# Optimization experiments

Measured on AMD Instinct MI355X. Metric: run time of the kernel, lower is better.

The kernel has to match this reference:

```python
import jax
import jax.numpy as jnp
from jax import lax

D_MODEL = 1024
BATCH = 2
SEQ = 16384
DEPTH = 2

GRID_W = 64
CTX_LEN = 256
Q_BLOCK = 128
WINDOW = 128
ROPE_BASE = 10000.0
EPS = 1e-6
NEG_INF = -1e30

MLA_HEADS = 8
MLA_NOPE = 64
MLA_ROPE = 32
MLA_V = 64
MLA_Q_RANK = 256
MLA_KV_RANK = 256

GQA_HEADS = 8
GQA_KV_HEADS = 2
GQA_DIM = 64

WIN_HEADS = 8
WIN_KV_HEADS = 2
WIN_DIM = 64

CONV_CH = 512
CONV_K = 3

AB_MIX = MLA_HEADS * MLA_V + GQA_HEADS * GQA_DIM
AB_SPLIT = (MLA_Q_RANK, MLA_KV_RANK, MLA_ROPE,
            GQA_HEADS * GQA_DIM, GQA_KV_HEADS * GQA_DIM, GQA_KV_HEADS * GQA_DIM,
            AB_MIX)
AB_IN = sum(AB_SPLIT)
CD_MIX = WIN_HEADS * WIN_DIM + CONV_CH
CD_SPLIT = (WIN_HEADS * WIN_DIM, WIN_KV_HEADS * WIN_DIM, WIN_KV_HEADS * WIN_DIM,
            CONV_CH, CONV_CH, CONV_CH, CD_MIX)
CD_IN = sum(CD_SPLIT)


def rmsnorm(x, gain=None):
    xf = x.astype(jnp.float32)
    y = xf * lax.rsqrt(jnp.mean(xf * xf, axis=-1, keepdims=True) + EPS)
    if gain is not None:
        y = y * gain.astype(jnp.float32)
    return y.astype(x.dtype)


def adaln(x, mod):
    shift, scale, gate = jnp.split(mod, 3, axis=-1)
    return rmsnorm(x) * (1.0 + scale) + shift, gate


def split_cols(t, sizes):
    out, off = [], 0
    for n in sizes:
        out.append(t[..., off:off + n])
        off += n
    return out


def grid_positions(n):
    rows = n // GRID_W
    row = jnp.repeat(jnp.arange(rows, dtype=jnp.float32), GRID_W)
    col = jnp.tile(jnp.arange(GRID_W, dtype=jnp.float32), rows)
    return row, col


def rope_1d(x, pos):
    half = x.shape[-1] // 2
    inv = ROPE_BASE ** (-jnp.arange(half, dtype=jnp.float32) / half)
    ang = pos[:, None] * inv[None, :]
    cos = jnp.cos(ang)[:, None, :].astype(x.dtype)
    sin = jnp.sin(ang)[:, None, :].astype(x.dtype)
    x1, x2 = x[..., :half], x[..., half:]
    return jnp.concatenate([x1 * cos - x2 * sin, x2 * cos + x1 * sin], axis=-1)


def axial_rope(x, row, col):
    half = x.shape[-1] // 2
    return jnp.concatenate([rope_1d(x[..., :half], row), rope_1d(x[..., half:], col)], axis=-1)


def rope_tail(x, rot_dim, row, col):
    return jnp.concatenate([x[..., :-rot_dim], axial_rope(x[..., -rot_dim:], row, col)], axis=-1)


def ctx_attention(q, k, v, sink=None):
    b, l, h, d = q.shape
    hk = k.shape[2]
    g = h // hk
    qg = q.reshape(b, l, hk, g, d)
    s = jnp.einsum('bqkgd,bnkd->bkgqn', qg, k, preferred_element_type=jnp.float32) * (d ** -0.5)
    if sink is not None:
        sk = jnp.broadcast_to(sink.reshape(hk, g).astype(jnp.float32)[None, :, :, None, None], (b, hk, g, l, 1))
        p = jax.nn.softmax(jnp.concatenate([s, sk], axis=-1), axis=-1)[..., :l]
    else:
        p = jax.nn.softmax(s, axis=-1)
    o = jnp.einsum('bkgqn,bnkd->bqkgd', p.astype(v.dtype), v)
    return o.reshape(b, l, h, v.shape[-1])


def joint_dense_attention(q, k, v, kc, vc):
    b, s, h, d = q.shape
    hk = k.shape[2]
    g = h // hk
    nb = s // Q_BLOCK
    kk = jnp.concatenate([kc, k], axis=1)
    vv = jnp.concatenate([vc, v], axis=1)
    qb = jnp.moveaxis(q.reshape(b, nb, Q_BLOCK, hk, g, d), 1, 0)

    def block(qi):
        sc = jnp.einsum('bqkgd,bnkd->bkgqn', qi, kk, preferred_element_type=jnp.float32) * (d ** -0.5)
        p = jax.nn.softmax(sc, axis=-1)
        return jnp.einsum('bkgqn,bnkd->bqkgd', p.astype(vv.dtype), vv)

    o = lax.map(block, qb)
    return jnp.moveaxis(o, 0, 1).reshape(b, s, h, v.shape[-1])


def joint_window_attention(q, k, v, kc, vc, sink):
    b, s, h, d = q.shape
    hk = k.shape[2]
    g = h // hk
    nb = s // Q_BLOCK
    l = kc.shape[1]
    pad = ((0, 0), (Q_BLOCK, Q_BLOCK), (0, 0), (0, 0))
    kp, vp = jnp.pad(k, pad), jnp.pad(v, pad)

    def bands(t):
        return jnp.concatenate(
            [t[:, j * Q_BLOCK: j * Q_BLOCK + s].reshape(b, nb, Q_BLOCK, hk, t.shape[-1]) for j in range(3)], axis=2)

    kb = jnp.moveaxis(bands(kp), 1, 0)
    vb = jnp.moveaxis(bands(vp), 1, 0)
    qb = jnp.moveaxis(q.reshape(b, nb, Q_BLOCK, hk, g, d), 1, 0)
    blk = jnp.arange(nb)[:, None, None] * Q_BLOCK
    qpos = blk + jnp.arange(Q_BLOCK)[None, :, None]
    kpos = blk - Q_BLOCK + jnp.arange(3 * Q_BLOCK)[None, None, :]
    mask = (jnp.abs(qpos - kpos) <= WINDOW) & (kpos >= 0) & (kpos < s)
    sink_l = sink.reshape(hk, g).astype(jnp.float32)
    scale = d ** -0.5

    def block(args):
        qi, ki, vi, mi = args
        s_loc = jnp.einsum('bqkgd,bmkd->bkgqm', qi, ki, preferred_element_type=jnp.float32) * scale
        s_loc = jnp.where(mi[None, None, None], s_loc, NEG_INF)
        s_ctx = jnp.einsum('bqkgd,blkd->bkgql', qi, kc, preferred_element_type=jnp.float32) * scale
        s_snk = jnp.broadcast_to(sink_l[None, :, :, None, None], (b, hk, g, Q_BLOCK, 1))
        p = jax.nn.softmax(jnp.concatenate([s_ctx, s_loc, s_snk], axis=-1), axis=-1)
        return (jnp.einsum('bkgql,blkd->bqkgd', p[..., :l].astype(vc.dtype), vc)
                + jnp.einsum('bkgqm,bmkd->bqkgd', p[..., l:l + 3 * Q_BLOCK].astype(vi.dtype), vi))

    o = lax.map(block, (qb, kb, vb, mask))
    return jnp.moveaxis(o, 0, 1).reshape(b, s, h, v.shape[-1])


def short_conv(u, w):
    ch = u.shape[-1]
    return lax.conv_general_dilated(u, w[:, None, :].astype(u.dtype), window_strides=(1,),
                                    padding=((CONV_K // 2, CONV_K // 2),),
                                    dimension_numbers=('NWC', 'WIO', 'NWC'), feature_group_count=ch)


def heads_ab(pp, cq_gain, ckv_gain, w_uq, w_ukv, q_gain, k_gain, qg_gain, kg_gain):
    cq, ckv, kr, gq, gk, gv, gate = split_cols(pp, AB_SPLIT)
    lead = pp.shape[:-1]
    qa = (rmsnorm(cq, cq_gain) @ w_uq).reshape(lead + (MLA_HEADS, MLA_NOPE + MLA_ROPE))
    kv = (rmsnorm(ckv, ckv_gain) @ w_ukv).reshape(lead + (MLA_HEADS, MLA_NOPE + MLA_V))
    kr_h = jnp.broadcast_to(kr[..., None, :], lead + (MLA_HEADS, MLA_ROPE))
    ka = jnp.concatenate([kv[..., :MLA_NOPE], kr_h], axis=-1)
    va = kv[..., MLA_NOPE:]
    qb = rmsnorm(gq.reshape(lead + (GQA_HEADS, GQA_DIM)), qg_gain)
    kb = rmsnorm(gk.reshape(lead + (GQA_KV_HEADS, GQA_DIM)), kg_gain)
    vb = gv.reshape(lead + (GQA_KV_HEADS, GQA_DIM))
    return rmsnorm(qa, q_gain), rmsnorm(ka, k_gain), va, qb, kb, vb, gate


def ab_layer(x, xc, mod, mod_c, w_in, w_out, cq_gain, ckv_gain, w_uq, w_ukv, q_gain, k_gain,
             qg_gain, kg_gain, row, col, update_ctx):
    b, s, _ = x.shape
    h, gate = adaln(x, mod)
    hc, gate_c = adaln(xc, mod_c)
    wts = (cq_gain, ckv_gain, w_uq, w_ukv, q_gain, k_gain, qg_gain, kg_gain)
    qa, ka, va, qb, kb, vb, g = heads_ab(h @ w_in, *wts)
    qac, kac, vac, qbc, kbc, vbc, gc = heads_ab(hc @ w_in, *wts)
    qa, ka = rope_tail(qa, MLA_ROPE, row, col), rope_tail(ka, MLA_ROPE, row, col)
    qb, kb = axial_rope(qb, row, col), axial_rope(kb, row, col)
    oa = joint_dense_attention(qa, ka, va, kac, vac).reshape(b, s, -1)
    ob = joint_dense_attention(qb, kb, vb, kbc, vbc).reshape(b, s, -1)
    mix = jnp.concatenate([oa, ob], axis=-1) * jax.nn.silu(g)
    x = x + gate * (mix @ w_out)
    if update_ctx:
        l = xc.shape[1]
        oac = ctx_attention(qac, kac, vac).reshape(b, l, -1)
        obc = ctx_attention(qbc, kbc, vbc).reshape(b, l, -1)
        mixc = jnp.concatenate([oac, obc], axis=-1) * jax.nn.silu(gc)
        xc = xc + gate_c * (mixc @ w_out)
    return x, xc


def heads_cd(pp, q_gain, k_gain):
    pq, pk, pv, gb, gcc, gh, gate = split_cols(pp, CD_SPLIT)
    lead = pp.shape[:-1]
    q = rmsnorm(pq.reshape(lead + (WIN_HEADS, WIN_DIM)), q_gain)
    k = rmsnorm(pk.reshape(lead + (WIN_KV_HEADS, WIN_DIM)), k_gain)
    v = pv.reshape(lead + (WIN_KV_HEADS, WIN_DIM))
    return q, k, v, gb, gcc, gh, gate


def cd_layer(x, xc, mod, mod_c, w_in, w_out, q_gain, k_gain, sink, conv_w, row, col, update_ctx):
    b, s, _ = x.shape
    h, gate = adaln(x, mod)
    hc, gate_c = adaln(xc, mod_c)
    q, k, v, gb, gcv, gh, g = heads_cd(h @ w_in, q_gain, k_gain)
    qc, kc, vc, gbc, gcvc, ghc, gc = heads_cd(hc @ w_in, q_gain, k_gain)
    q, k = axial_rope(q, row, col), axial_rope(k, row, col)
    oc = joint_window_attention(q, k, v, kc, vc, sink).reshape(b, s, -1)
    od = gb * short_conv(gcv * gh, conv_w)
    mix = jnp.concatenate([oc, od], axis=-1) * jax.nn.silu(g)
    x = x + gate * (mix @ w_out)
    if update_ctx:
        l = xc.shape[1]
        occ = ctx_attention(qc, kc, vc, sink).reshape(b, l, -1)
        odc = gbc * short_conv(gcvc * ghc, conv_w)
        mixc = jnp.concatenate([occ, odc], axis=-1) * jax.nn.silu(gc)
        xc = xc + gate_c * (mixc @ w_out)
    return x, xc


def setup_inputs(seed: int = 0) -> dict:
    key = jax.random.key(seed)
    ks = iter(jax.random.split(key, 32))
    f32 = jnp.float32
    n_ab = (DEPTH + 1) // 2
    n_cd = DEPTH // 2

    def nrm(shape, scale):
        return jax.random.normal(next(ks), shape, f32) * scale

    def gain(shape):
        return 1.0 + 0.1 * jax.random.normal(next(ks), shape, f32)

    return {
        'x': nrm((BATCH, SEQ, D_MODEL), 1.0),
        'c': nrm((BATCH, D_MODEL), 1.0),
        'ctx': nrm((BATCH, CTX_LEN, D_MODEL), 1.0),
        'c_ctx': nrm((D_MODEL,), 1.0),
        'mod_w': nrm((DEPTH, D_MODEL, 3 * D_MODEL), D_MODEL ** -0.5),
        'mod_b': nrm((DEPTH, 3 * D_MODEL), 0.02),
        'ab_w_in': nrm((n_ab, D_MODEL, AB_IN), D_MODEL ** -0.5),
        'ab_w_out': nrm((n_ab, AB_MIX, D_MODEL), AB_MIX ** -0.5),
        'mla_cq_gain': gain((n_ab, MLA_Q_RANK)),
        'mla_ckv_gain': gain((n_ab, MLA_KV_RANK)),
        'mla_w_uq': nrm((n_ab, MLA_Q_RANK, MLA_HEADS * (MLA_NOPE + MLA_ROPE)), MLA_Q_RANK ** -0.5),
        'mla_w_ukv': nrm((n_ab, MLA_KV_RANK, MLA_HEADS * (MLA_NOPE + MLA_V)), MLA_KV_RANK ** -0.5),
        'mla_q_gain': gain((n_ab, MLA_NOPE + MLA_ROPE)),
        'mla_k_gain': gain((n_ab, MLA_NOPE + MLA_ROPE)),
        'gqa_q_gain': gain((n_ab, GQA_DIM)),
        'gqa_k_gain': gain((n_ab, GQA_DIM)),
        'cd_w_in': nrm((n_cd, D_MODEL, CD_IN), D_MODEL ** -0.5),
        'cd_w_out': nrm((n_cd, CD_MIX, D_MODEL), CD_MIX ** -0.5),
        'win_q_gain': gain((n_cd, WIN_DIM)),
        'win_k_gain': gain((n_cd, WIN_DIM)),
        'win_sink': nrm((n_cd, WIN_HEADS), 0.5),
        'conv_w': nrm((n_cd, CONV_K, CONV_CH), CONV_K ** -0.5),
    }


def reference(x, c, ctx, c_ctx, mod_w, mod_b, ab_w_in, ab_w_out, mla_cq_gain, mla_ckv_gain,
              mla_w_uq, mla_w_ukv, mla_q_gain, mla_k_gain, gqa_q_gain, gqa_k_gain,
              cd_w_in, cd_w_out, win_q_gain, win_k_gain, win_sink, conv_w):
    n = x.shape[1]
    row, col = grid_positions(n)
    sc = jax.nn.silu(c)
    scc = jax.nn.silu(c_ctx)
    xc = ctx
# ... rest of the reference not shown
```

## Files before the change

kernel.hip:

```cpp
#include <hip/hip_runtime.h>
#include <hip/hip_cooperative_groups.h>
#include <cstdio>
#include <cstdint>
namespace cg = cooperative_groups;

typedef unsigned short u16;
using bf16x8 = __attribute__((ext_vector_type(8))) short;
using s16x4  = __attribute__((ext_vector_type(4))) short;
using f32x16 = __attribute__((ext_vector_type(16))) float;
using u32x4  = __attribute__((ext_vector_type(4))) unsigned;
using u32x2  = __attribute__((ext_vector_type(2))) unsigned;

constexpr int NB = 2, SEQ = 16384, DM = 1024, CL = 256;
constexpr int NLAT = NB * SEQ;
constexpr int NROW = NLAT + NB * CL;
constexpr int KVLEN = CL + SEQ;
constexpr int KV2LEN = KVLEN + 128;
constexpr int LD_AB = 2432, LD_CD = 3328;
constexpr float EPS = 1e-6f;
constexpr float QS_A = 0.14724461f;
constexpr float QS_B = 0.18033688f;
constexpr float LOG2E = 1.4426950408889634f;

constexpr size_t OFF_MODV      = 0;
// ... 29 lines not shown

struct Params {
  const float *x, *c, *ctx, *c_ctx, *mod_w, *mod_b, *ab_w_in, *ab_w_out, *cq_gain, *ckv_gain, *w_uq, *w_ukv,
      *q_gain, *k_gain, *gq_gain, *gk_gain, *cd_w_in, *cd_w_out, *win_q_gain, *win_k_gain, *win_sink, *conv_w;
  float* out;
  char* ws;
  int ph_lo, ph_hi;
};

#define SBAR() __builtin_amdgcn_sched_barrier(0)
__device__ __forceinline__ int crow(int r, int hi) { return (r & 3) + 8 * (r >> 2) + 4 * hi; }
typedef float f32x2_t __attribute__((ext_vector_type(2)));
typedef __bf16 bf16x2_t __attribute__((ext_vector_type(2)));
__device__ __forceinline__ unsigned cvtpk(float lo, float hi) { f32x2_t v = {lo, hi}; bf16x2_t b = __builtin_convertvector(v, bf16x2_t); return __builtin_bit_cast(unsigned, b); }
__device__ __forceinline__ u16 f2bf(float x) { return (u16)(cvtpk(x, 0.f) & 0xffffu); }
__device__ __forceinline__ float bf2f(u16 x) { return __uint_as_float(((unsigned)x) << 16); }
__device__ __forceinline__ float bflo(unsigned w) { return __uint_as_float(w << 16); }
__device__ __forceinline__ float bfhi(unsigned w) { return __uint_as_float(w & 0xffff0000u); }
__device__ __forceinline__ float wave_sum(float v) {
#pragma unroll
  for (int o = 32; o >= 1; o >>= 1) v += __shfl_xor(v, o);
  return v;
}
__device__ __forceinline__ int opaque_tid() { int t = threadIdx.x; asm volatile("" : "+v"(t)); return t; }
__device__ __forceinline__ float vmaxabs(const float* g, int n) { float m = 0.f; for (int i = 0; i < n; ++i) m = fmaxf(m, fabsf(g[i])); return m; }
__device__ __forceinline__ float silu_f(float g) { return g / (1.f + __expf(-g)); }


__device__ __forceinline__ void gbar(unsigned* cnt, unsigned target) {
  asm volatile("s_waitcnt vmcnt(0)" ::: "memory");
  __syncthreads();
  if (threadIdx.x == 0) {
    __builtin_amdgcn_fence(__ATOMIC_RELEASE, "agent");
    asm volatile("s_waitcnt vmcnt(0)" ::: "memory");
    __hip_atomic_fetch_add(cnt, 1u, __ATOMIC_RELAXED, __HIP_MEMORY_SCOPE_AGENT);
    unsigned sp = 0;
    while (__hip_atomic_load(cnt, __ATOMIC_RELAXED, __HIP_MEMORY_SCOPE_AGENT) < target) { __builtin_amdgcn_s_sleep(1); if (++sp > (1u << 24)) break; }
    __builtin_amdgcn_fence(__ATOMIC_ACQUIRE, "agent");
    asm volatile("s_waitcnt vmcnt(0)" ::: "memory");
  }
  __syncthreads();
}


#define XB_TMO      128
#define XB_XCNT(j)  (256  + 64 * (j))
#define XB_XSUB(j)  (1280 + 64 * (j))
#define XB_XGEN(j)  (2304 + 64 * (j))
#define XB_TOP      3328
#define XB_TOPGEN   3392
#define XCD_BAR_WORDS 3456
#define XB_SPIN_CAP (1u << 20)
#define LAS __attribute__((address_space(3)))
__device__ __forceinline__ unsigned xb_ld(unsigned* p)              { return __hip_atomic_load(p, __ATOMIC_RELAXED, __HIP_MEMORY_SCOPE_AGENT); }
__device__ __forceinline__ unsigned xb_add(unsigned* p, unsigned v) { return __hip_atomic_fetch_add(p, v, __ATOMIC_RELAXED, __HIP_MEMORY_SCOPE_AGENT); }
__device__ __forceinline__ unsigned xb_xcc_id() { return (unsigned)__builtin_amdgcn_s_getreg((3 << 11) | 20) & 0xFu; }
#define XB_SPIN(cond, bar) do { unsigned _sp = 0; while (cond) { __builtin_amdgcn_s_sleep(1); \
    if ((++_sp & 255u) == 0u) { if (xb_ld(&(bar)[XB_TMO])) break; if (_sp > XB_SPIN_CAP) { atomicAdd(&(bar)[XB_TMO], 1u); break; } } } } while (0)
struct XcdBarrier { unsigned* bar; unsigned x; volatile LAS unsigned* st; };
__device__ __forceinline__ XcdBarrier xcd_barrier_post(unsigned* bar, volatile LAS unsigned* st) {
  XcdBarrier b; b.bar = bar; b.x = xb_xcc_id(); b.st = st;
  if (threadIdx.x == 0) (void)xb_add(&bar[XB_XCNT(b.x)], 1u);
  return b;
}
__device__ __forceinline__ void xcd_barrier_complete(unsigned* bar, unsigned x, unsigned& nloc, unsigned& nx) {
  const unsigned G = gridDim.x * gridDim.y * gridDim.z;
  unsigned sum, cnt, mine, sp = 0u;
  for (;;) {
    sum = 0u; cnt = 0u; mine = 0u;
#pragma unroll
    for (unsigned j = 0; j < 16; ++j) { const unsigned c = xb_ld(&bar[XB_XCNT(j)]); sum += c; cnt += (c > 0u) ? 1u : 0u; mine = (j == x) ? c : mine; }
    if (sum == G) break;
    __builtin_amdgcn_s_sleep(1);
    if ((++sp & 255u) == 0u) { if (xb_ld(&bar[XB_TMO])) break; if (sp > XB_SPIN_CAP) { atomicAdd(&bar[XB_TMO], 1u); break; } }
  }
  nloc = mine > 0u ? mine : 1u; nx = cnt > 0u ? cnt : 1u;
}
__device__ __forceinline__ void xcd_barrier(const XcdBarrier& b) {
  asm volatile("s_waitcnt vmcnt(0)" ::: "memory");
  __syncthreads();
  if (threadIdx.x == 0) {
    unsigned* bar = b.bar;
    __builtin_amdgcn_s_waitcnt(0);
    unsigned nloc = b.st[0], nx = b.st[1];
    if (nloc == 0u) { xcd_barrier_complete(bar, b.x, nloc, nx); b.st[0] = nloc; b.st[1] = nx; }
    const unsigned old = xb_add(&bar[XB_XSUB(b.x)], 1u);
    const unsigned gen = old / nloc;
    if (old + 1u == (gen + 1u) * nloc) {
      __builtin_amdgcn_fence(__ATOMIC_RELEASE, "agent");
      asm volatile("s_waitcnt vmcnt(0)" ::: "memory");
      const unsigned og = xb_add(&bar[XB_TOP], 1u);
      const unsigned tg = og / nx;
      if (og + 1u == (tg + 1u) * nx) xb_add(&bar[XB_TOPGEN], 1u);
      else XB_SPIN(xb_ld(&bar[XB_TOPGEN]) == tg, bar);
      __builtin_amdgcn_fence(__ATOMIC_ACQUIRE, "agent");
      xb_add(&bar[XB_XGEN(b.x)], 1u);
      asm volatile("s_waitcnt vmcnt(0)" ::: "memory");
    } else {
      XB_SPIN(xb_ld(&bar[XB_XGEN(b.x)]) == gen, bar);
      __builtin_amdgcn_fence(__ATOMIC_ACQUIRE, "agent");
      asm volatile("s_waitcnt vmcnt(0)" ::: "memory");
    }
  }
  __syncthreads();
}

__device__ void mod_unit(const Params& p, int u, char* lds) {
  const int tid = opaque_tid();
  const int layer = u / 96, n0 = (u % 96) * 32, col = tid & 31, ks = tid >> 5;
  const float* W = p.mod_w + (size_t)layer * 1024 * 3072 + n0 + col;
  float a0 = 0, a1 = 0, a2 = 0;
  for (int k = ks * 64; k < ks * 64 + 64; ++k) {
    float w = W[(size_t)k * 3072];
    a0 += silu_f(p.c[k]) * w; a1 += silu_f(p.c[1024 + k]) * w; a2 += silu_f(p.c_ctx[k]) * w;
  }
  float* red = (float*)lds;
  red[(0 * 16 + ks) * 32 + col] = a0; red[(1 * 16 + ks) * 32 + col] = a1; red[(2 * 16 + ks) * 32 + col] = a2;
  __syncthreads();
  if (tid < 96) {
    int w = tid >> 5, cc = tid & 31; float s = 0;
    for (int i = 0; i < 16; ++i) s += red[(w * 16 + i) * 32 + cc];
    float* modv = (float*)(p.ws + OFF_MODV);
    modv[(layer * 3 + w) * 3072 + n0 + cc] = s + p.mod_b[layer * 3072 + n0 + cc];
  }
  __syncthreads();
}

__device__ void transpose_unit(const Params& p, int u, char* lds) {
  const float* src; const float* gain = nullptr; int K, N; u16* dst; int ul;
  if (u < 608)       { ul = u;        src = p.ab_w_in;  K = 1024; N = 2336; dst = (u16*)(p.ws + OFF_WT_IN_AB); }
  else if (u < 864)  { ul = u - 608;  src = p.ab_w_out; K = 1024; N = 1024; dst = (u16*)(p.ws + OFF_WT_OUT_AB); }
  else if (u < 912)  { ul = u - 864;  src = p.w_uq;     K = 256;  N = 768;  dst = (u16*)(p.ws + OFF_WT_UQ); gain = p.cq_gain; }
  else if (u < 976)  { ul = u - 912;  src = p.w_ukv;    K = 256;  N = 1024; dst = (u16*)(p.ws + OFF_WT_UKV); gain = p.ckv_gain; }
  else if (u < 1808) { ul = u - 976;  src = p.cd_w_in;  K = 1024; N = 3328; dst = (u16*)(p.ws + OFF_WT_IN_CD); }
  else               { ul = u - 1808; src = p.cd_w_out; K = 1024; N = 1024; dst = (u16*)(p.ws + OFF_WT_OUT_CD); }
  const int nkt = K / 64, kt = ul % nkt, nt = ul / nkt, k0 = kt * 64, n0 = nt * 64, tid = opaque_tid();
  float* tile = (float*)lds;
#pragma unroll
  for (int e = 0; e < 8; ++e) {
    int i = (tid >> 6) + 8 * e, j = tid & 63, n = n0 + j;
    float v = (n < N) ? src[(size_t)(k0 + i) * N + n] : 0.f;
    if (gain) v *= gain[k0 + i];
    tile[i * 65 + j] = v;
  }
  __syncthreads();
#pragma unroll
  for (int e = 0; e < 8; ++e) {
    int i2 = (tid >> 6) + 8 * e, j2 = tid & 63;
    dst[(size_t)(n0 + i2) * K + k0 + j2] = f2bf(tile[j2 * 65 + i2]);
  }
  __syncthreads();
}

__device__ void adaln_phase(const float* xlat, const u16* xlat_bf, const float* xctx, const float* modl, u16* H) {
  const int tid = opaque_tid(), lane = tid & 63, gw = blockIdx.x * 8 + (tid >> 6), nw = gridDim.x * 8;
  for (int r = gw; r < NROW; r += nw) {
    if (xlat_bf != nullptr && r < NLAT) {
      const float* m = modl + (r >> 14) * 3072;
      u32x4 w[2]; float f[16]; float ss = 0;
#pragma unroll
      for (int i = 0; i < 2; ++i) w[i] = *(const u32x4*)(xlat_bf + (size_t)r * 1024 + 8 * (lane + 64 * i));
#pragma unroll
      for (int i = 0; i < 2; ++i)
#pragma unroll
        for (int e = 0; e < 4; ++e) { f[i * 8 + 2 * e] = bflo(w[i][e]); f[i * 8 + 2 * e + 1] = bfhi(w[i][e]); }
#pragma unroll
      for (int e = 0; e < 16; ++e) ss += f[e] * f[e];
      ss = wave_sum(ss);
      const float rstd = rsqrtf(ss * (1.f / 1024) + EPS);
#pragma unroll
      for (int i = 0; i < 2; ++i) {
        const int c = 8 * (lane + 64 * i);
        const float4 sh0 = *(const float4*)(m + c), sh1 = *(const float4*)(m + c + 4), sc0 = *(const float4*)(m + 1024 + c), sc1 = *(const float4*)(m + 1024 + c + 4);
        const float shv[8] = {sh0.x, sh0.y, sh0.z, sh0.w, sh1.x, sh1.y, sh1.z, sh1.w}, scv[8] = {sc0.x, sc0.y, sc0.z, sc0.w, sc1.x, sc1.y, sc1.z, sc1.w};
        float y[8];
#pragma unroll
        for (int e = 0; e < 8; ++e) y[e] = f[i * 8 + e] * rstd * (1.f + scv[e]) + shv[e];
        const u32x4 o = {cvtpk(y[0], y[1]), cvtpk(y[2], y[3]), cvtpk(y[4], y[5]), cvtpk(y[6], y[7])};
        *(u32x4*)(H + (size_t)r * 1024 + c) = o;
      }
      continue;
    }
    const float* src = r < NLAT ? xlat + (size_t)r * 1024 : xctx + (size_t)(r - NLAT) * 1024;
    const float* m = modl + (r < NLAT ? (r >> 14) : 2) * 3072;
    float4 v[4]; float ss = 0;
#pragma unroll
    for (int i = 0; i < 4; ++i) { v[i] = ((const float4*)src)[lane + 64 * i]; ss += v[i].x * v[i].x + v[i].y * v[i].y + v[i].z * v[i].z + v[i].w * v[i].w; }
    ss = wave_sum(ss);
    const float rstd = rsqrtf(ss * (1.f / 1024) + EPS);
#pragma unroll
    for (int i = 0; i < 4; ++i) {
      int c = 4 * (lane + 64 * i);
      float4 sh = *(const float4*)(m + c), sc = *(const float4*)(m + 1024 + c);
      float y0 = v[i].x * rstd * (1.f + sc.x) + sh.x, y1 = v[i].y * rstd * (1.f + sc.y) + sh.y;
      float y2 = v[i].z * rstd * (1.f + sc.z) + sh.z, y3 = v[i].w * rstd * (1.f + sc.w) + sh.w;
      u32x2 o = {cvtpk(y0, y1), cvtpk(y2, y3)};
      *(u32x2*)(H + (size_t)r * 1024 + c) = o;
    }
  }
}

#define GSWZ(row, colB) ((row) * 128 + ((colB) ^ ((((row) >> 1) & 7) << 4)))
struct ResPre { float4 v[16]; u32x2 w[16]; };
struct GPre { bf16x8 ra[4], rb[2]; };
__device__ __forceinline__ void gemm_preload(const u16* __restrict__ A, int lda, const u16* __restrict__ Bt, int ldb, int m0, int n0, GPre& g) {
  const int tid = opaque_tid(), srow = tid >> 3, sch = tid & 7;
  const u16* ap = A + (size_t)(m0 + srow) * lda + sch * 8;
  const u16* bp = Bt + (size_t)(n0 + srow) * ldb + sch * 8;
#pragma unroll
  for (int i = 0; i < 4; ++i) g.ra[i] = *(const bf16x8*)(ap + (size_t)(64 * i) * lda);
#pragma unroll
  for (int i = 0; i < 2; ++i) g.rb[i] = *(const bf16x8*)(bp + (size_t)(64 * i) * ldb);
}
template <int PRE>
__device__ __forceinline__ void gemm_tile(const u16* __restrict__ A, int lda, const u16* __restrict__ Bt, int ldb, int K,
                                          int m0, int n0, f32x16 (&acc)[2][2], char* lds, GPre& g, const void* resp = nullptr, ResPre* rp = nullptr) {
  const int tid = opaque_tid(), wid = tid >> 6, lane = tid & 63, r32 = lane & 31, hi = lane >> 5;
  const int wm = wid & 3, wn = wid >> 2;
  char* As = lds;
  char* Bs = lds + 98304;
  const int srow = tid >> 3, sch = tid & 7;
  const u16* ap = A + (size_t)(m0 + srow) * lda + sch * 8;
  const u16* bp = Bt + (size_t)(n0 + srow) * ldb + sch * 8;
  const int sw = GSWZ(srow, sch * 16);
  bf16x8 (&ra)[4] = g.ra; bf16x8 (&rb)[2] = g.rb;
#pragma unroll
  for (int i = 0; i < 2; ++i) for (int j = 0; j < 2; ++j) acc[i][j] = f32x16{};
  const int nk = K / 64;
  __syncthreads();
#pragma unroll
  for (int i = 0; i < 4; ++i) *(bf16x8*)(As + sw + i * 8192) = ra[i];
#pragma unroll
  for (int i = 0; i < 2; ++i) *(bf16x8*)(Bs + sw + i * 8192) = rb[i];
  if (1 < nk) {
#pragma unroll
    for (int i = 0; i < 4; ++i) ra[i] = *(const bf16x8*)(ap + (size_t)(64 * i) * lda + 64);
#pragma unroll
    for (int i = 0; i < 2; ++i) rb[i] = *(const bf16x8*)(bp + (size_t)(64 * i) * ldb + 64);
  }
  __syncthreads();
  const int arow0 = wm * 64 + r32, brow0 = wn * 64 + r32;
  int st = 0;
  for (int kt = 0; kt < nk; ++kt) {
    const int stn = (st == 2) ? 0 : st + 1;
    if (kt + 1 < nk) {
      char* An = As + stn * 32768; char* Bn = Bs + stn * 16384;
#pragma unroll
      for (int i = 0; i < 4; ++i) *(bf16x8*)(An + sw + i * 8192) = ra[i];
#pragma unroll
      for (int i = 0; i < 2; ++i) *(bf16x8*)(Bn + sw + i * 8192) = rb[i];
    }
    if (kt + 2 < nk) {
#pragma unroll
      for (int i = 0; i < 4; ++i) ra[i] = *(const bf16x8*)(ap + (size_t)(64 * i) * lda + (kt + 2) * 64);
#pragma unroll
      for (int i = 0; i < 2; ++i) rb[i] = *(const bf16x8*)(bp + (size_t)(64 * i) * ldb + (kt + 2) * 64);
    }
    if (PRE == 1 && kt == 0) {
#pragma unroll
      for (int q = 0; q < 16; ++q) rp->v[q] = *(const float4*)((const float*)resp + (size_t)((q >> 3) * 32 + 4 * (q & 7)) * 1024);
    }
    if (PRE == 2 && kt == 0) {
#pragma unroll
      for (int q = 0; q < 16; ++q) rp->w[q] = *(const u32x2*)((const u16*)resp + (size_t)((q >> 3) * 32 + 4 * (q & 7)) * 1024);
    }
    SBAR();
    const char* Ac = As + st * 32768; const char* Bc = Bs + st * 16384;
#pragma unroll
    for (int kk = 0; kk < 4; ++kk) {
      const int cb = kk * 32 + hi * 16;
      bf16x8 a0 = *(const bf16x8*)(Ac + GSWZ(arow0, cb));
      bf16x8 a1 = *(const bf16x8*)(Ac + GSWZ(arow0 + 32, cb));
      bf16x8 b0 = *(const bf16x8*)(Bc + GSWZ(brow0, cb));
      bf16x8 b1 = *(const bf16x8*)(Bc + GSWZ(brow0 + 32, cb));
      acc[0][0] = __builtin_amdgcn_mfma_f32_32x32x16_bf16(a0, b0, acc[0][0], 0, 0, 0);
      acc[0][1] = __builtin_amdgcn_mfma_f32_32x32x16_bf16(a0, b1, acc[0][1], 0, 0, 0);
      acc[1][0] = __builtin_amdgcn_mfma_f32_32x32x16_bf16(a1, b0, acc[1][0], 0, 0, 0);
      acc[1][1] = __builtin_amdgcn_mfma_f32_32x32x16_bf16(a1, b1, acc[1][1], 0, 0, 0);
    }
    __syncthreads();
    st = stn;
  }
}

struct TileIter {
  int f, fend, step, MT, NT;
  __device__ __forceinline__ TileIter(int MT_, int NT_) : MT(MT_), NT(NT_) {
    const int T = MT_ * NT_, bid = blockIdx.x, nblk = gridDim.x;
    if (nblk == 256) { const int x = bid & 7, cl = bid >> 3; f = (int)(((long)T * x) >> 3) + cl; fend = (int)(((long)T * (x + 1)) >> 3); step = 32; }
    else { f = bid; fend = T; step = nblk; }
  }
  __device__ __forceinline__ bool valid() const { return f < fend; }
  __device__ __forceinline__ void next() { f += step; }
  __device__ __forceinline__ void get(int& mt, int& nt) const {
    const int full = (MT >> 2) * 4 * NT;
    if (f < full) { const int g = f / (4 * NT), rem = f - g * 4 * NT; nt = rem >> 2; mt = g * 4 + (rem & 3); }
    else { const int rem = f - full, gs = MT - (MT >> 2) * 4; nt = rem / gs; mt = (MT >> 2) * 4 + (rem - nt * gs); }
  }
};

__device__ __forceinline__ void epi_bf16(f32x16 (&acc)[2][2], u16* C, int ldc, int m0, int n0, char* lds) {
  const int tid = opaque_tid(), wid = tid >> 6, lane = tid & 63, r32 = lane & 31, hi = lane >> 5;
  const int wm = wid & 3, wn = wid >> 2;
  char* wl = lds + wid * 9216;
#pragma unroll
  for (int i = 0; i < 2; ++i)
#pragma unroll
    for (int j = 0; j < 2; ++j)
#pragma unroll
      for (int r = 0; r < 16; ++r) *(u16*)(wl + (i * 32 + crow(r, hi)) * 144 + (j * 32 + r32) * 2) = f2bf(acc[i][j][r]);
  asm volatile("s_waitcnt lgkmcnt(0)" ::: "memory");
  const int rr = lane >> 3, ch = lane & 7;
  u16* cbase = C + (size_t)(m0 + wm * 64 + rr) * ldc + n0 + wn * 64 + ch * 8;
#pragma unroll
  for (int k = 0; k < 8; ++k) {
    const u32x4 v = *(const u32x4*)(wl + (rr + 8 * k) * 144 + ch * 16);
    *(u32x4*)(cbase + (size_t)(8 * k) * ldc) = v;
  }
}
template <bool IN_BF, bool OUT_BF>
__device__ __forceinline__ void epi_res(f32x16 (&acc)[2][2], const ResPre& rp, void* outp, const float* gsrc, int n0, char* lds) {
  const int tid = opaque_tid(), wid = tid >> 6, lane = tid & 63, r32 = lane & 31, hi = lane >> 5;
  const int wn = wid >> 2;
  char* wl = lds + wid * 8704;
  const int rl = lane >> 4, c4 = lane & 15;
  const float4 g = *(const float4*)(gsrc + n0 + wn * 64 + 4 * c4);
#pragma unroll
  for (int i = 0; i < 2; ++i) {
#pragma unroll
    for (int j = 0; j < 2; ++j)
#pragma unroll
      for (int r = 0; r < 16; ++r) *(float*)(wl + crow(r, hi) * 272 + (j * 32 + r32) * 4) = acc[i][j][r];
    asm volatile("s_waitcnt lgkmcnt(0)" ::: "memory");
#pragma unroll
    for (int k = 0; k < 8; ++k) {
      const float4 a = *(const float4*)(wl + (rl + 4 * k) * 272 + c4 * 16);
      float4 x;
// ... 363 lines not shown
  for (int r = 0; r < 16; ++r) { const int orow = wid * 32 + crow(r, hi);
#pragma unroll
    for (int d0 = 0; d0 < 2; ++d0) {
      const float g = bf2f(gate0[(size_t)orow * LDG + d0 * 32 + r32]);
      mix0[(size_t)orow * 1024 + d0 * 32 + r32] = f2bf(o[d0][r] * rli[r] * silu_f(g));
    } }
#undef TROW
#undef SLOAD
#undef SWRITE
#undef MASKT
}

template <int NQK, int LDG, int RING>
__device__ __forceinline__ void attn_body2(const u16* __restrict__ Qb, const u16* __restrict__ Kh, const u16* __restrict__ Vh,
                                           const int NT, const float mbound, u16* __restrict__ mix0, const u16* __restrict__ gate0, char* lds) {
  constexpr int DK = NQK * 16;
  constexpr int SHM_V = 8192, SHM_K = 17408;
  int tid_ = threadIdx.x; asm volatile("" : "+v"(tid_));
  const int tid = tid_, wid = __builtin_amdgcn_readfirstlane(tid >> 6), lane = tid & 63, r32 = lane & 31, hi = lane >> 5;
  char* V_lds = lds; char* K_lds = lds + 5 * SHM_V;
  float* wsf = (float*)(lds + 5 * SHM_V + 5 * SHM_K) + wid * 64;
  float lsA = 0, lsB = 0; f32x16 oA[2] = {}, oB[2] = {}; bf16x8 qA[NQK], qB[NQK];
  const float shift = mbound > 80.f ? mbound - 80.f : 0.f;
  const u16* Qw = Qb + (size_t)(wid * 64 + r32) * DK + hi * 8;
#pragma unroll
  for (int d0 = 0; d0 < NQK; ++d0) { qA[d0] = *(const bf16x8*)(Qw + d0 * 16); qB[d0] = *(const bf16x8*)(Qw + 32 * DK + d0 * 16); }
  const int srow = tid >> 3, sc8 = tid & 7;
  const int kst0 = KSWZ(srow, sc8 * 16), kst1 = KSWZ(srow, 128 + sc8 * 16), vst = v_st2(srow, sc8 * 8);
  const int vb0 = (int)(uintptr_t)V_lds + v_rd_base(lane);
  const bool k1on = (NQK == 6) && (sc8 < 4);
  const unsigned koff0 = srow * DK + sc8 * 8, voff0 = srow * 64 + sc8 * 8;
  struct { bf16x8 k0, k1, v0; } st[RING == 1 ? 2 : 1];
#define SLOAD(i, kr) do { const u16* kp_ = Kh + (unsigned)((kr) * DK); st[i].k0 = *(const bf16x8*)(kp_ + koff0);   \
    if (k1on) st[i].k1 = *(const bf16x8*)(kp_ + koff0 + 64);                                                           \
    const u16* vp_ = Vh + (unsigned)((kr) * 64); st[i].v0 = *(const bf16x8*)(vp_ + voff0); } while (0)
#define SWRITE(b, i) do { *(bf16x8*)(K_lds + (b) * SHM_K + kst0) = st[i].k0; if (k1on) *(bf16x8*)(K_lds + (b) * SHM_K + kst1) = st[i].k1; \
    *(bf16x8*)(V_lds + (b) * SHM_V + vst) = st[i].v0; } while (0)
#define NXS(x) ((x) + 1 == 5 ? 0 : (x) + 1)
#define UNIT(PN0, PN1, QN, KS, PO0, PO1, LSO, OO, VS) do {                                                                      \
    qkt_fin<NQK>(PN0, PN1, K_lds + (KS) * SHM_K, QN, r32, hi, shift, PO0, PO1, LSO, pa0, pa1, pa2, pa3); SBAR();               \
    pv_exp(OO, vb0 + (VS) * SHM_V, pa0, pa1, pa2, pa3, PN0, PN1); SBAR(); } while (0)
  f32x16 pA0, pA1, pB0, pB1; bf16x8 pa0, pa1, pa2, pa3;
  if constexpr (RING == 1) {
  __syncthreads();
  SLOAD(0, 0); asm volatile("s_waitcnt vmcnt(0)" ::: "memory"); SWRITE(0, 0);
  SLOAD(0, 64); SWRITE(1, 0);
  SLOAD(0, 128); SWRITE(2, 0);
  if (3 < NT) SLOAD(0, 3 * 64);
  if (4 < NT) SLOAD(1, 4 * 64);
  __syncthreads();
  qkt<NQK>(pA0, pA1, K_lds, qA, r32, hi, shift); expall(pA0, pA1);
  int c = 0;
  for (int i = 0; 2 * i + 2 < NT; ++i) {
    const int s1 = NXS(c), s2 = NXS(s1), s3 = NXS(s2), s4 = NXS(s3);
    SBAR(); if (2 * i + 3 < NT) SWRITE(s3, 0); if (2 * i + 4 < NT) SWRITE(s4, 1);
    if (2 * i + 5 < NT) SLOAD(0, (2 * i + 5) * 64); if (2 * i + 6 < NT) SLOAD(1, (2 * i + 6) * 64); SBAR();
    UNIT(pB0, pB1, qB, c, pA0, pA1, lsA, oA, c);
    UNIT(pA0, pA1, qA, s1, pB0, pB1, lsB, oB, c);
    UNIT(pB0, pB1, qB, s1, pA0, pA1, lsA, oA, s1);
    UNIT(pA0, pA1, qA, s2, pB0, pB1, lsB, oB, s1);
    __syncthreads();
    c = s2;
  }
  { const int s1 = NXS(c);
    UNIT(pB0, pB1, qB, c, pA0, pA1, lsA, oA, c);
    UNIT(pA0, pA1, qA, s1, pB0, pB1, lsB, oB, c);
    UNIT(pB0, pB1, qB, s1, pA0, pA1, lsA, oA, s1);
    finishSM(pB0, pB1, lsB, pa0, pa1, pa2, pa3); SBAR();
    pv_all(oB, vb0 + s1 * SHM_V, pa0, pa1, pa2, pa3); }
  } else if constexpr (RING == 2) {
    __syncthreads();
    SLOAD(0, 0); asm volatile("s_waitcnt vmcnt(0)" ::: "memory"); SWRITE(0, 0);
    SLOAD(0, 64); SWRITE(1, 0);
    SLOAD(0, 128); SWRITE(2, 0);
    if (3 < NT) SLOAD(0, 3 * 64);
    __syncthreads();
    qkt<NQK>(pA0, pA1, K_lds, qA, r32, hi, shift); expall(pA0, pA1);
    int c = 0;
    for (int i = 0; 2 * i + 2 < NT; ++i) {
      const int s1 = NXS(c), s2 = NXS(s1), s3 = NXS(s2), s4 = NXS(s3);
      SBAR(); if (2 * i + 3 < NT) SWRITE(s3, 0); if (2 * i + 4 < NT) SLOAD(0, (2 * i + 4) * 64); SBAR();
      UNIT(pB0, pB1, qB, c, pA0, pA1, lsA, oA, c);
      UNIT(pA0, pA1, qA, s1, pB0, pB1, lsB, oB, c);
      SBAR(); if (2 * i + 4 < NT) SWRITE(s4, 0); if (2 * i + 5 < NT) SLOAD(0, (2 * i + 5) * 64); SBAR();
      UNIT(pB0, pB1, qB, s1, pA0, pA1, lsA, oA, s1);
      UNIT(pA0, pA1, qA, s2, pB0, pB1, lsB, oB, s1);
      __syncthreads();
      c = s2;
    }
    { const int s1 = NXS(c);
      UNIT(pB0, pB1, qB, c, pA0, pA1, lsA, oA, c);
      UNIT(pA0, pA1, qA, s1, pB0, pB1, lsB, oB, c);
      UNIT(pB0, pB1, qB, s1, pA0, pA1, lsA, oA, s1);
      finishSM(pB0, pB1, lsB, pa0, pa1, pa2, pa3); SBAR();
      pv_all(oB, vb0 + s1 * SHM_V, pa0, pa1, pa2, pa3); }
  } else {
#define NX3(x) ((x) + 1 == 3 ? 0 : (x) + 1)
    __syncthreads();
    SLOAD(0, 0); asm volatile("s_waitcnt vmcnt(0)" ::: "memory"); SWRITE(0, 0);
    SLOAD(0, 64); SWRITE(1, 0);
    if (2 < NT) SLOAD(0, 128);
    __syncthreads();
    qkt<NQK>(pA0, pA1, K_lds, qA, r32, hi, shift); expall(pA0, pA1);
    int c = 0;
    for (int t = 0; t + 1 < NT; ++t) {
      const int s1 = NX3(c), s2 = NX3(s1);
      SBAR(); if (t + 2 < NT) SWRITE(s2, 0);
      if (t + 3 < NT) SLOAD(0, (t + 3) * 64); SBAR();
      UNIT(pB0, pB1, qB, c, pA0, pA1, lsA, oA, c);
      UNIT(pA0, pA1, qA, s1, pB0, pB1, lsB, oB, c);
      __syncthreads();
      c = s1;
    }
    UNIT(pB0, pB1, qB, c, pA0, pA1, lsA, oA, c);
    finishSM(pB0, pB1, lsB, pa0, pa1, pa2, pa3); SBAR();
    pv_all(oB, vb0 + c * SHM_V, pa0, pa1, pa2, pa3);
#undef NX3
  }
#undef UNIT
#undef NXS
#undef SLOAD
#undef SWRITE
  float lA, lB;
  { auto rr = __builtin_amdgcn_permlane32_swap(__float_as_uint(lsA), __float_as_uint(lsA), false, false); lA = __uint_as_float(rr[0]) + __uint_as_float(rr[1]); }
  { auto rr = __builtin_amdgcn_permlane32_swap(__float_as_uint(lsB), __float_as_uint(lsB), false, false); lB = __uint_as_float(rr[0]) + __uint_as_float(rr[1]); }
  if (hi == 0) { wsf[r32] = lA; wsf[32 + r32] = lB; }
  asm volatile("s_waitcnt lgkmcnt(0)" ::: "memory");
#pragma unroll
  for (int g = 0; g < 2; ++g) {
    float rli[16];
#pragma unroll
    for (int r = 0; r < 16; ++r) rli[r] = __builtin_amdgcn_rcpf(wsf[g * 32 + crow(r, hi)]);
#pragma unroll
    for (int r = 0; r < 16; ++r) { const int orow = wid * 64 + g * 32 + crow(r, hi);
#pragma unroll
      for (int d0 = 0; d0 < 2; ++d0) {
        const float gt = bf2f(gate0[(size_t)orow * LDG + d0 * 32 + r32]);
        const float ov = g == 0 ? oA[d0][r] : oB[d0][r];
        mix0[(size_t)orow * 1024 + d0 * 32 + r32] = f2bf(ov * rli[r] * silu_f(gt));
      } }
  }
}

__global__ void __launch_bounds__(512, 1) mega(Params p) {
  extern __shared__ __attribute__((aligned(16))) char lds[];
  cg::grid_group grid = cg::this_grid();
  const int bid = blockIdx.x, nblk = gridDim.x;
  char* ws = p.ws;
  float* modv = (float*)(ws + OFF_MODV);
  u16* H = (u16*)(ws + OFF_H);
  u16* PP = (u16*)(ws + OFF_PP);
  float* XC1 = (float*)(ws + OFF_XC1);
  unsigned* xbar = (unsigned*)(ws + OFF_END);
  if (bid == 0) for (int i = threadIdx.x; i < XCD_BAR_WORDS; i += 512) __hip_atomic_store(xbar + i, 0u, __ATOMIC_RELAXED, __HIP_MEMORY_SCOPE_AGENT);
  volatile LAS unsigned* xst = (volatile LAS unsigned*)(lds + LDS_BYTES - 256);
  if (threadIdx.x == 0) { xst[0] = 0u; xst[1] = 0u; }
  XcdBarrier xb; xb.bar = xbar; xb.x = 0u; xb.st = xst;

  if (p.ph_lo <= 0 && 0 < p.ph_hi) {
  for (int u = bid; u < 192; u += nblk) mod_unit(p, u, lds);
  }
  if (p.ph_lo <= 0 && 0 + 1 < p.ph_hi) { grid.sync(); xb = xcd_barrier_post(xbar, xst); }
  if (p.ph_lo <= 1 && 1 < p.ph_hi) {
  for (int u = bid; u < 2064; u += nblk) transpose_unit(p, u, lds);
  adaln_phase(p.x, nullptr, p.ctx, modv, H);
  }
  if (p.ph_lo <= 1 && 1 + 1 < p.ph_hi) xcd_barrier(xb);
  if (p.ph_lo <= 2 && 2 < p.ph_hi) {
  { TileIter ti(130, 19); GPre g; int nt = 0, mt = 0; const u16* Wt = (const u16*)(ws + OFF_WT_IN_AB);
    if (ti.valid()) { ti.get(mt, nt); gemm_preload(H, 1024, Wt, 1024, mt * 256, nt * 128, g); }
    while (ti.valid()) {
      f32x16 acc[2][2]; const int m0 = mt * 256, n0 = nt * 128;
      gemm_tile<0>(H, 1024, Wt, 1024, 1024, m0, n0, acc, lds, g);
      ti.next(); if (ti.valid()) { ti.get(mt, nt); gemm_preload(H, 1024, Wt, 1024, mt * 256, nt * 128, g); }
      epi_bf16(acc, PP, LD_AB, m0, n0, lds);
    } }
  }
  if (p.ph_lo <= 2 && 2 + 1 < p.ph_hi) xcd_barrier(xb);
  if (p.ph_lo <= 3 && 3 < p.ph_hi) {
  { TileIter ti(130, 14); GPre g; int nt = 0, mt = 0;
    const u16* Wq = (const u16*)(ws + OFF_WT_UQ); const u16* Wkv = (const u16*)(ws + OFF_WT_UKV);
    if (ti.valid()) { ti.get(mt, nt); gemm_preload(nt < 6 ? PP : PP + 256, LD_AB, nt < 6 ? Wq : Wkv, 256, mt * 256, (nt < 6 ? nt : nt - 6) * 128, g); }
    while (ti.valid()) {
      f32x16 acc[2][2]; const int m0 = mt * 256, cn = nt, n0 = (nt < 6 ? nt : nt - 6) * 128;
      gemm_tile<0>(cn < 6 ? PP : PP + 256, LD_AB, cn < 6 ? Wq : Wkv, 256, 256, m0, n0, acc, lds, g);
      ti.next(); if (ti.valid()) { ti.get(mt, nt); gemm_preload(nt < 6 ? PP : PP + 256, LD_AB, nt < 6 ? Wq : Wkv, 256, mt * 256, (nt < 6 ? nt : nt - 6) * 128, g); }
      if (cn < 6) epi_bf16(acc, H, 768, m0, n0, lds); else epi_bf16(acc, (u16*)p.out, 1024, m0, n0, lds);
    } }
  }
  if (p.ph_lo <= 3 && 3 + 1 < p.ph_hi) xcd_barrier(xb);
  if (p.ph_lo <= 4 && 4 < p.ph_hi) {
  finalize0(p);
  }
  if (p.ph_lo <= 4 && 4 + 1 < p.ph_hi) xcd_barrier(xb);
  if (p.ph_lo <= 5 && 5 < p.ph_hi) {
  const float mbA = LOG2E * 9.7979590f * 1.02f * vmaxabs(p.q_gain, 96) * vmaxabs(p.k_gain, 96);
  const float mbB = LOG2E * 8.f * 1.02f * vmaxabs(p.gq_gain, 64) * vmaxabs(p.gk_gain, 64);
  for (int it = bid; it < 1056; it += nblk) {
    if (it < 512) {
      const int round = it >> 8, blk = it & 255, xcd = blk & 7, cl = blk >> 3;
      const int pair = xcd * 2 + round, b = pair >> 3, h = pair & 7, qoff = cl * 512;
      const size_t r0 = (size_t)b * SEQ + qoff;
      attn_body2<6, LD_AB, 2>((const u16*)(ws + OFF_QA) + ((size_t)(b * 8 + h) * SEQ + qoff) * 96,
                                  (const u16*)(ws + OFF_KA) + (size_t)(b * 8 + h) * KVLEN * 96, (const u16*)(ws + OFF_VA) + (size_t)(b * 8 + h) * KVLEN * 64,
                                  KVLEN / 64, mbA, H + r0 * 1024 + h * 64, PP + r0 * LD_AB + 1312 + h * 64, lds);
    } else if (it < 1024) {
      const int i2 = it - 512, g = i2 >> 8, blk = i2 & 255, xcd = blk & 7, cl = blk >> 3;
      const int pi = xcd >> 1, b = pi >> 1, kvh = pi & 1, idx = (xcd & 1) * 64 + g * 32 + cl;
      const int h = kvh * 4 + (idx >> 5), qoff = (idx & 31) * 512;
      const size_t r0 = (size_t)b * SEQ + qoff;
      attn_body2<4, LD_AB, 1>((const u16*)(ws + OFF_QB) + ((size_t)(b * 8 + h) * SEQ + qoff) * 64,
                           (const u16*)(ws + OFF_KB) + (size_t)(b * 2 + kvh) * KVLEN * 64, (const u16*)(ws + OFF_VB) + (size_t)(b * 2 + kvh) * KVLEN * 64,
                           KVLEN / 64, mbB, H + r0 * 1024 + 512 + h * 64, PP + r0 * LD_AB + 1312 + 512 + h * 64, lds);
    } else {
      const int ci = it - 1024, b = (ci >> 3) & 1, h = ci & 7; const bool mla = ci < 16; const int kvh = mla ? h : (h >> 2);
      const size_t r0 = (size_t)NLAT + b * CL, qrow = (size_t)(b * 8 + h) * CL;
      if (mla) attn_body<6, 0, LD_AB>((const u16*)(ws + OFF_QCA) + qrow * 96, (const u16*)(ws + OFF_KA) + (size_t)(b * 8 + kvh) * KVLEN * 96,
                                      (const u16*)(ws + OFF_VA) + (size_t)(b * 8 + kvh) * KVLEN * 64, CL / 64, 0, 0.f, mbA, H + r0 * 1024 + h * 64, PP + r0 * LD_AB + 1312 + h * 64, lds);
      else attn_body<4, 0, LD_AB>((const u16*)(ws + OFF_QCB) + qrow * 64, (const u16*)(ws + OFF_KB) + (size_t)(b * 2 + kvh) * KVLEN * 64,
                                  (const u16*)(ws + OFF_VB) + (size_t)(b * 2 + kvh) * KVLEN * 64, CL / 64, 0, 0.f, mbB, H + r0 * 1024 + 512 + h * 64, PP + r0 * LD_AB + 1312 + 512 + h * 64, lds);
    }
  }
  }
  if (p.ph_lo <= 5 && 5 + 1 < p.ph_hi) xcd_barrier(xb);
  if (p.ph_lo <= 6 && 6 < p.ph_hi) {
  { TileIter ti(130, 8); GPre g; int nt = 0, mt = 0; const u16* Wt = (const u16*)(ws + OFF_WT_OUT_AB);
    if (ti.valid()) { ti.get(mt, nt); gemm_preload(H, 1024, Wt, 1024, mt * 256, nt * 128, g); }
    while (ti.valid()) {
      f32x16 acc[2][2]; const int m0 = mt * 256, n0 = nt * 128; const bool lat = m0 < NLAT;
      const int tid_ = opaque_tid(), wid_ = tid_ >> 6, lane_ = tid_ & 63;
      const size_t eoff = (size_t)((lat ? m0 : m0 - NLAT) + (wid_ & 3) * 64 + (lane_ >> 4)) * 1024 + n0 + (wid_ >> 2) * 64 + 4 * (lane_ & 15);
      ResPre rp;
      gemm_tile<1>(H, 1024, Wt, 1024, 1024, m0, n0, acc, lds, g, (lat ? p.x : p.ctx) + eoff, &rp);
      ti.next(); if (ti.valid()) { ti.get(mt, nt); gemm_preload(H, 1024, Wt, 1024, mt * 256, nt * 128, g); }
      if (lat) epi_res<false, true>(acc, rp, (u16*)(ws + OFF_X1B) + eoff, modv + (m0 >> 14) * 3072 + 2048, n0, lds);
      else epi_res<false, false>(acc, rp, XC1 + eoff, modv + 2 * 3072 + 2048, n0, lds);
    } }
  }
  if (p.ph_lo <= 6 && 6 + 1 < p.ph_hi) xcd_barrier(xb);
  if (p.ph_lo <= 7 && 7 < p.ph_hi) {
  adaln_phase(nullptr, (const u16*)(ws + OFF_X1B), XC1, modv + 3 * 3072, H);
  }
  if (p.ph_lo <= 7 && 7 + 1 < p.ph_hi) xcd_barrier(xb);
  if (p.ph_lo <= 8 && 8 < p.ph_hi) {
  { TileIter ti(130, 26); GPre g; int nt = 0, mt = 0; const u16* Wt = (const u16*)(ws + OFF_WT_IN_CD);
    if (ti.valid()) { ti.get(mt, nt); gemm_preload(H, 1024, Wt, 1024, mt * 256, nt * 128, g); }
    while (ti.valid()) {
      f32x16 acc[2][2]; const int m0 = mt * 256, n0 = nt * 128;
      gemm_tile<0>(H, 1024, Wt, 1024, 1024, m0, n0, acc, lds, g);
      ti.next(); if (ti.valid()) { ti.get(mt, nt); gemm_preload(H, 1024, Wt, 1024, mt * 256, nt * 128, g); }
      epi_bf16(acc, PP, LD_CD, m0, n0, lds);
    } }
  }
  if (p.ph_lo <= 8 && 8 + 1 < p.ph_hi) xcd_barrier(xb);
  if (p.ph_lo <= 9 && 9 < p.ph_hi) {
  finalize1(p);
  }
  if (p.ph_lo <= 9 && 9 + 1 < p.ph_hi) xcd_barrier(xb);
  if (p.ph_lo <= 10 && 10 < p.ph_hi) {
  const float mbW = LOG2E * 8.f * 1.02f * vmaxabs(p.win_q_gain, 64) * vmaxabs(p.win_k_gain, 64);
  for (int it = bid; it < 1024; it += nblk) {
    const int g = it >> 8, blk = it & 255, xcd = blk & 7, cl = blk >> 3;
    const int pi = xcd >> 1, b = pi >> 1, kvh = pi & 1, idx = (xcd & 1) * 128 + g * 32 + cl;
    const int h = kvh * 4 + (idx >> 6), qblk = idx & 63;
    const size_t r0 = (size_t)b * SEQ + qblk * 256;
    attn_body<4, 1, LD_CD>((const u16*)(ws + OFF_Q2) + ((size_t)(b * 8 + h) * SEQ + qblk * 256) * 64,
                    (const u16*)(ws + OFF_K2) + (size_t)(b * 2 + kvh) * KV2LEN * 64, (const u16*)(ws + OFF_V2) + (size_t)(b * 2 + kvh) * KV2LEN * 64,
                    12, qblk * 256, p.win_sink[h] * LOG2E, mbW, H + r0 * 1024 + h * 64, PP + r0 * LD_CD + 2304 + h * 64, lds);
  }
  }
  if (p.ph_lo <= 10 && 10 + 1 < p.ph_hi) xcd_barrier(xb);
  if (p.ph_lo <= 11 && 11 < p.ph_hi) {
  { TileIter ti(128, 8); GPre g; int nt = 0, mt = 0; const u16* Wt = (const u16*)(ws + OFF_WT_OUT_CD);
    if (ti.valid()) { ti.get(mt, nt); gemm_preload(H, 1024, Wt, 1024, mt * 256, nt * 128, g); }
    while (ti.valid()) {
      f32x16 acc[2][2]; const int m0 = mt * 256, n0 = nt * 128;
      const int tid_ = opaque_tid(), wid_ = tid_ >> 6, lane_ = tid_ & 63;
      const size_t eoff = (size_t)(m0 + (wid_ & 3) * 64 + (lane_ >> 4)) * 1024 + n0 + (wid_ >> 2) * 64 + 4 * (lane_ & 15);
      ResPre rp;
      gemm_tile<2>(H, 1024, Wt, 1024, 1024, m0, n0, acc, lds, g, (const u16*)(ws + OFF_X1B) + eoff, &rp);
      ti.next(); if (ti.valid()) { ti.get(mt, nt); gemm_preload(H, 1024, Wt, 1024, mt * 256, nt * 128, g); }
      epi_res<true, false>(acc, rp, p.out + eoff, modv + 3 * 3072 + (m0 >> 14) * 3072 + 2048, n0, lds);
    } }
  }
}

extern "C" void kernel_launch(void* const* d_in, const int* in_sizes, int n_in, void* d_out, int out_size, void* d_ws, size_t ws_size, hipStream_t stream) {
  static int grid_blocks = 0;
  if (!grid_blocks) {
    if (n_in != 22 || out_size != NLAT * DM || ws_size < OFF_END + 16384) {
      fprintf(stderr, "kernel_launch: shape/ws mismatch n_in %d out %d ws %zu need %zu\n", n_in, out_size, ws_size, (size_t)OFF_END);
      return;
    }
    if (hipFuncSetAttribute((const void*)mega, hipFuncAttributeMaxDynamicSharedMemorySize, LDS_BYTES) != hipSuccess) {
      fprintf(stderr, "kernel_launch: hipFuncSetAttribute failed\n"); return;
    }
    int dev = 0, cus = 0, per_cu = 0;
    (void)hipGetDevice(&dev);
    (void)hipDeviceGetAttribute(&cus, hipDeviceAttributeMultiprocessorCount, dev);
    (void)hipOccupancyMaxActiveBlocksPerMultiprocessor(&per_cu, mega, 512, LDS_BYTES);
    if (per_cu < 1) { fprintf(stderr, "kernel_launch: occupancy 0\n"); return; }
    grid_blocks = cus;
  }
  Params p{};
  p.x = (const float*)d_in[0]; p.c = (const float*)d_in[1]; p.ctx = (const float*)d_in[2]; p.c_ctx = (const float*)d_in[3];
  p.mod_w = (const float*)d_in[4]; p.mod_b = (const float*)d_in[5]; p.ab_w_in = (const float*)d_in[6]; p.ab_w_out = (const float*)d_in[7];
  p.cq_gain = (const float*)d_in[8]; p.ckv_gain = (const float*)d_in[9]; p.w_uq = (const float*)d_in[10]; p.w_ukv = (const float*)d_in[11];
  p.q_gain = (const float*)d_in[12]; p.k_gain = (const float*)d_in[13]; p.gq_gain = (const float*)d_in[14]; p.gk_gain = (const float*)d_in[15];
  p.cd_w_in = (const float*)d_in[16]; p.cd_w_out = (const float*)d_in[17]; p.win_q_gain = (const float*)d_in[18]; p.win_k_gain = (const float*)d_in[19];
  p.win_sink = (const float*)d_in[20]; p.conv_w = (const float*)d_in[21];
  p.out = (float*)d_out; p.ws = (char*)d_ws;
#if MULTI_LAUNCH
  for (int ph = 0; ph < 12; ++ph) {
    p.ph_lo = ph; p.ph_hi = ph + 1;
    hipLaunchKernelGGL(mega, dim3(grid_blocks), dim3(512), LDS_BYTES, stream, p);
  }
#else
  p.ph_lo = 0; p.ph_hi = 12;
  void* args[] = {&p};
  hipError_t e = hipLaunchCooperativeKernel((void*)mega, dim3(grid_blocks), dim3(512), args, LDS_BYTES, stream);
  if (e != hipSuccess) fprintf(stderr, "cooperative launch failed: %s (grid %d)\n", hipGetErrorString(e), grid_blocks);
#endif
}
```

Before: 3.892 ms.

## Prefetch adaLN rows and replace the initial grid sync with a pre-zeroed XCD barrier

The adaLN pass over latent rows now sits in a templated loop that loads the next row while the current one is being normalised. It also caches the shift and scale vectors per batch instead of reloading them on every row. The barrier words are now zeroed by a host memset before the launch, so the first cooperative grid.sync can be replaced by the custom XCD barrier. This removes one full grid synchronisation and hides some load latency in the adaLN phase. The costs are an extra memset launch and higher register pressure from double-buffered loads.

After: 3.866 ms. Within noise of the previous version (-0.7%).

```diff
diff --git a/kernel.hip b/kernel.hip
--- a/kernel.hip
+++ b/kernel.hip
@@ -205,37 +205,55 @@
   __syncthreads();
 }
 
+template <bool BF>
+__device__ __forceinline__ void adaln_latent(const void* __restrict__ xsrc, const float* __restrict__ modl, u16* __restrict__ H, int gw, int nw, int lane) {
+  constexpr int NV = BF ? 2 : 4;
+  constexpr int CW = BF ? 8 : 4;
+  u32x4 cur[NV], nxt[NV];
+  float sh[NV][CW], sc[NV][CW];
+  auto ld = [&](u32x4 (&d)[NV], int r) {
+#pragma unroll
+    for (int i = 0; i < NV; ++i)
+      d[i] = BF ? *(const u32x4*)((const u16*)xsrc + (size_t)r * 1024 + 8 * (lane + 64 * i)) : *(const u32x4*)((const float*)xsrc + (size_t)r * 1024 + 4 * (lane + 64 * i));
+  };
+  int r = gw; if (r < NLAT) ld(cur, r);
+  int lastb = -1;
+  for (; r < NLAT; r += nw) {
+    const int rn = r + nw;
+    if (rn < NLAT) ld(nxt, rn);
+    const int b = r >> 14;
+    if (b != lastb) { lastb = b; const float* m = modl + b * 3072;
+#pragma unroll
+      for (int i = 0; i < NV; ++i)
+#pragma unroll
+        for (int e = 0; e < CW; ++e) { sh[i][e] = m[CW * (lane + 64 * i) + e]; sc[i][e] = 1.f + m[1024 + CW * (lane + 64 * i) + e]; } }
+    float f[NV][CW]; float ss = 0;
+#pragma unroll
+    for (int i = 0; i < NV; ++i)
+#pragma unroll
+      for (int e = 0; e < CW; ++e) {
+        f[i][e] = BF ? ((e & 1) ? bfhi(cur[i][e >> 1]) : bflo(cur[i][e >> 1])) : __uint_as_float(cur[i][e]);
+        ss += f[i][e] * f[i][e]; }
+    ss = wave_sum(ss);
+    const float rstd = rsqrtf(ss * (1.f / 1024) + EPS);
+#pragma unroll
+    for (int i = 0; i < NV; ++i) {
+      float y[CW];
+#pragma unroll
+      for (int e = 0; e < CW; ++e) y[e] = f[i][e] * rstd * sc[i][e] + sh[i][e];
+      if (BF) { const u32x4 o = {cvtpk(y[0], y[1]), cvtpk(y[2], y[3]), cvtpk(y[4 % CW], y[5 % CW]), cvtpk(y[6 % CW], y[7 % CW])}; *(u32x4*)(H + (size_t)r * 1024 + 8 * (lane + 64 * i)) = o; }
+      else { const u32x2 o = {cvtpk(y[0], y[1]), cvtpk(y[2], y[3])}; *(u32x2*)(H + (size_t)r * 1024 + 4 * (lane + 64 * i)) = o; }
+    }
+#pragma unroll
+    for (int i = 0; i < NV; ++i) cur[i] = nxt[i];
+  }
+}
 __device__ void adaln_phase(const float* xlat, const u16* xlat_bf, const float* xctx, const float* modl, u16* H) {
   const int tid = opaque_tid(), lane = tid & 63, gw = blockIdx.x * 8 + (tid >> 6), nw = gridDim.x * 8;
-  for (int r = gw; r < NROW; r += nw) {
-    if (xlat_bf != nullptr && r < NLAT) {
-      const float* m = modl + (r >> 14) * 3072;
-      u32x4 w[2]; float f[16]; float ss = 0;
-#pragma unroll
-      for (int i = 0; i < 2; ++i) w[i] = *(const u32x4*)(xlat_bf + (size_t)r * 1024 + 8 * (lane + 64 * i));
-#pragma unroll
-      for (int i = 0; i < 2; ++i)
-#pragma unroll
-        for (int e = 0; e < 4; ++e) { f[i * 8 + 2 * e] = bflo(w[i][e]); f[i * 8 + 2 * e + 1] = bfhi(w[i][e]); }
-#pragma unroll
-      for (int e = 0; e < 16; ++e) ss += f[e] * f[e];
-      ss = wave_sum(ss);
-      const float rstd = rsqrtf(ss * (1.f / 1024) + EPS);
-#pragma unroll
-      for (int i = 0; i < 2; ++i) {
-        const int c = 8 * (lane + 64 * i);
-        const float4 sh0 = *(const float4*)(m + c), sh1 = *(const float4*)(m + c + 4), sc0 = *(const float4*)(m + 1024 + c), sc1 = *(const float4*)(m + 1024 + c + 4);
-        const float shv[8] = {sh0.x, sh0.y, sh0.z, sh0.w, sh1.x, sh1.y, sh1.z, sh1.w}, scv[8] = {sc0.x, sc0.y, sc0.z, sc0.w, sc1.x, sc1.y, sc1.z, sc1.w};
-        float y[8];
-#pragma unroll
-        for (int e = 0; e < 8; ++e) y[e] = f[i * 8 + e] * rstd * (1.f + scv[e]) + shv[e];
-        const u32x4 o = {cvtpk(y[0], y[1]), cvtpk(y[2], y[3]), cvtpk(y[4], y[5]), cvtpk(y[6], y[7])};
-        *(u32x4*)(H + (size_t)r * 1024 + c) = o;
-      }
-      continue;
-    }
-    const float* src = r < NLAT ? xlat + (size_t)r * 1024 : xctx + (size_t)(r - NLAT) * 1024;
-    const float* m = modl + (r < NLAT ? (r >> 14) : 2) * 3072;
+  if (xlat_bf != nullptr) adaln_latent<true>(xlat_bf, modl, H, gw, nw, lane); else adaln_latent<false>(xlat, modl, H, gw, nw, lane);
+  for (int r = NLAT + gw; r < NROW; r += nw) {
+    const float* src = xctx + (size_t)(r - NLAT) * 1024;
+    const float* m = modl + 2 * 3072;
     float4 v[4]; float ss = 0;
 #pragma unroll
     for (int i = 0; i < 4; ++i) { v[i] = ((const float4*)src)[lane + 64 * i]; ss += v[i].x * v[i].x + v[i].y * v[i].y + v[i].z * v[i].z + v[i].w * v[i].w; }
@@ -905,15 +923,16 @@
   u16* PP = (u16*)(ws + OFF_PP);
   float* XC1 = (float*)(ws + OFF_XC1);
   unsigned* xbar = (unsigned*)(ws + OFF_END);
-  if (bid == 0) for (int i = threadIdx.x; i < XCD_BAR_WORDS; i += 512) __hip_atomic_store(xbar + i, 0u, __ATOMIC_RELAXED, __HIP_MEMORY_SCOPE_AGENT);
   volatile LAS unsigned* xst = (volatile LAS unsigned*)(lds + LDS_BYTES - 256);
   if (threadIdx.x == 0) { xst[0] = 0u; xst[1] = 0u; }
-  XcdBarrier xb; xb.bar = xbar; xb.x = 0u; xb.st = xst;
+  __syncthreads();
+  XcdBarrier xb = xcd_barrier_post(xbar, xst);
+  if (p.ph_lo > 1000) grid.sync();
 
   if (p.ph_lo <= 0 && 0 < p.ph_hi) {
   for (int u = bid; u < 192; u += nblk) mod_unit(p, u, lds);
   }
-  if (p.ph_lo <= 0 && 0 + 1 < p.ph_hi) { grid.sync(); xb = xcd_barrier_post(xbar, xst); }
+  if (p.ph_lo <= 0 && 0 + 1 < p.ph_hi) xcd_barrier(xb);
   if (p.ph_lo <= 1 && 1 < p.ph_hi) {
   for (int u = bid; u < 2064; u += nblk) transpose_unit(p, u, lds);
   adaln_phase(p.x, nullptr, p.ctx, modv, H);
@@ -1070,6 +1089,7 @@
   }
 #else
   p.ph_lo = 0; p.ph_hi = 12;
+  if (hipMemsetAsync((char*)d_ws + OFF_END, 0, XCD_BAR_WORDS * 4, stream) != hipSuccess) { fprintf(stderr, "kernel_launch: hipMemsetAsync of the barrier words failed\n"); return; }
   void* args[] = {&p};
   hipError_t e = hipLaunchCooperativeKernel((void*)mega, dim3(grid_blocks), dim3(512), args, LDS_BYTES, stream);
   if (e != hipSuccess) fprintf(stderr, "cooperative launch failed: %s (grid %d)\n", hipGetErrorString(e), grid_blocks);
```
